# Optimization experiments

Measured on AMD Instinct MI355X. Metric: run time of the kernel, lower is better.

## Reference

```python
"""Hybrid bidirectional encoder layer (Hymba-style parallel head groups).

One trunk layer = macaron SwiGLU half-step -> parallel token mixing (banded
windowed GQA with sink logits + bidirectional chunkwise retention) through one
combined input projection and one output projection -> macaron SwiGLU
half-step; then a final RMSNorm. The same parameter arrays are applied to two
request groups:
  x_prompt (BATCH, SEQ, D_MODEL)         -> y_prompt (BATCH, SEQ, D_MODEL)
  x_sample (DEC_BATCH, DEC_SEQ, D_MODEL) -> y_sample (DEC_BATCH, DEC_SEQ, D_MODEL)
"""
import jax, jax.numpy as jnp
from jax import lax

D_MODEL = 1024
BATCH = 4
SEQ = 8192
DEPTH = 1
DEC_BATCH = 8
DEC_SEQ = 2048

MIX_WIDTH = D_MODEL
ATTN_WIDTH = MIX_WIDTH // 2
RET_WIDTH = MIX_WIDTH - ATTN_WIDTH
ATTN_HEAD_DIM = 64
N_ATTN_HEADS = ATTN_WIDTH // ATTN_HEAD_DIM
N_KV_HEADS = 2
GQA_GROUP = N_ATTN_HEADS // N_KV_HEADS
WINDOW = 128
ATTN_BLOCK = 128
ROT_DIM = ATTN_HEAD_DIM // 4
ROPE_THETA = 500000.0
RET_HEAD_DIM = 128
N_RET_HEADS = RET_WIDTH // RET_HEAD_DIM
RET_CHUNK = 128
RET_ROT_THETA = 10000.0
D_FF = 2816
EPS = 1e-6
NEG_BIG = -1e30
D_IN = (N_ATTN_HEADS * ATTN_HEAD_DIM + 2 * N_KV_HEADS * ATTN_HEAD_DIM
        + 4 * RET_WIDTH)


def _rmsnorm(x, g):
    xf = x.astype(jnp.float32)
    y = xf * lax.rsqrt(jnp.mean(xf * xf, axis=-1, keepdims=True) + EPS)
    return (y * g.astype(jnp.float32)).astype(x.dtype)


def _swiglu(x, w_gate, w_up, w_down):
    return (jax.nn.silu(x @ w_gate) * (x @ w_up)) @ w_down


def _rotate(x, cos, sin):
    half = x.shape[-1] // 2
    x1, x2 = x[..., :half], x[..., half:]
    return jnp.concatenate([x1 * cos - x2 * sin, x2 * cos + x1 * sin], axis=-1)


def _banded_sink_attention(q, k, v, sink):
    """q (B,S,Hq,d), k/v (B,S,Hkv,d), sink (Hq,). Each query attends to keys with
    |i-j| <= WINDOW plus a per-head sink logit in the softmax denominator."""
    B, S = q.shape[0], q.shape[1]
    C = ATTN_BLOCK
    NB = S // C
    d = ATTN_HEAD_DIM
    qb = q.reshape(B, NB, C, N_KV_HEADS, GQA_GROUP, d) * (d ** -0.5)
    pad = ((0, 0), (C, C), (0, 0), (0, 0))
    kp = jnp.pad(k, pad).reshape(B, NB + 2, C, N_KV_HEADS, d)
    vp = jnp.pad(v, pad).reshape(B, NB + 2, C, N_KV_HEADS, d)
    kw = jnp.concatenate([kp[:, :-2], kp[:, 1:-1], kp[:, 2:]], axis=2)
    vw = jnp.concatenate([vp[:, :-2], vp[:, 1:-1], vp[:, 2:]], axis=2)
    scores = jnp.einsum('bnqhgd,bnkhd->bnhgqk', qb, kw,
                        preferred_element_type=jnp.float32)
    qpos = jnp.arange(NB)[:, None] * C + jnp.arange(C)[None, :]
    kpos = jnp.arange(NB)[:, None] * C - C + jnp.arange(3 * C)[None, :]
    rel = kpos[:, None, :] - qpos[:, :, None]
    valid = (jnp.abs(rel) <= WINDOW) & (kpos >= 0)[:, None, :] & (kpos < S)[:, None, :]
    scores = jnp.where(valid[None, :, None, None], scores, NEG_BIG)
    sink_l = sink.astype(jnp.float32).reshape(N_KV_HEADS, GQA_GROUP)[None, None, :, :, None, None]
    m = jnp.maximum(jnp.max(scores, axis=-1, keepdims=True), sink_l)
    p = jnp.exp(scores - m)
    p = p / (jnp.sum(p, axis=-1, keepdims=True) + jnp.exp(sink_l - m))
    out = jnp.einsum('bnhgqk,bnkhd->bnqhgd', p.astype(v.dtype), vw)
    return out.reshape(B, S, N_ATTN_HEADS * d)


def _retention_one_direction(q, k, v, log_decay):
    """Chunkwise-recurrent retention, one direction (j <= i).
    q,k (B,H,S,dk), v (B,H,S,dv), log_decay (H,) negative. Returns float32 (B,H,S,dv)."""
    B, H, S, dk = q.shape
    dv = v.shape[-1]
    C = RET_CHUNK
    NC = S // C
    ld = log_decay.astype(jnp.float32)
    qc = q.astype(jnp.float32).reshape(B, H, NC, C, dk)
    kc = k.astype(jnp.float32).reshape(B, H, NC, C, dk)
    vc = v.astype(jnp.float32).reshape(B, H, NC, C, dv)
    idx = jnp.arange(C, dtype=jnp.float32)
    diff = idx[:, None] - idx[None, :]
    D = jnp.where(diff >= 0, jnp.exp(ld[:, None, None] * jnp.maximum(diff, 0.0)), 0.0)
    inner = jnp.einsum('bhnid,bhnjd->bhnij', qc, kc) * D[None, :, None]
    o_inner = jnp.einsum('bhnij,bhnje->bhnie', inner, vc)
    k_to_end = kc * jnp.exp(ld[:, None] * (C - 1.0 - idx))[None, :, None, :, None]
    kv_chunk = jnp.einsum('bhnjd,bhnje->nbhde', k_to_end, vc)
    chunk_decay = jnp.exp(ld * C)[None, :, None, None]

    def step(state, kv_n):
        return state * chunk_decay + kv_n, state

    _, states_prev = lax.scan(step, jnp.zeros((B, H, dk, dv), jnp.float32), kv_chunk)
    q_from_start = qc * jnp.exp(ld[:, None] * (idx + 1.0))[None, :, None, :, None]
    o_cross = jnp.einsum('bhnid,nbhde->bhnie', q_from_start, states_prev)
    return (o_inner + o_cross).reshape(B, H, S, dv)


def _layer(x, ffn1_norm, ffn1_w_gate, ffn1_w_up, ffn1_w_down, mix_norm, w_in,
           attn_sink, attn_out_norm, ret_log_decay_fwd, ret_log_decay_bwd, w_out,
           ffn2_norm, ffn2_w_gate, ffn2_w_up, ffn2_w_down):
    B, S, _ = x.shape
    h = x + 0.5 * _swiglu(_rmsnorm(x, ffn1_norm), ffn1_w_gate, ffn1_w_up, ffn1_w_down)

    u = _rmsnorm(h, mix_norm)
    proj = u @ w_in
    o1 = N_ATTN_HEADS * ATTN_HEAD_DIM
    o2 = o1 + N_KV_HEADS * ATTN_HEAD_DIM
    o3 = o2 + N_KV_HEADS * ATTN_HEAD_DIM
    o4 = o3 + RET_WIDTH
    o5 = o4 + RET_WIDTH
    o6 = o5 + RET_WIDTH
    aq, ak, av, rq, rk, rv, rg = jnp.split(proj, [o1, o2, o3, o4, o5, o6], axis=-1)

    pos = jnp.arange(S, dtype=jnp.float32)

    inv_a = ROPE_THETA ** (-jnp.arange(0, ROT_DIM, 2, dtype=jnp.float32) / ROT_DIM)
    ang_a = pos[:, None] * inv_a[None, :]
    cos_a = jnp.cos(ang_a)[None, :, None, :].astype(x.dtype)
    sin_a = jnp.sin(ang_a)[None, :, None, :].astype(x.dtype)
    aq = aq.reshape(B, S, N_ATTN_HEADS, ATTN_HEAD_DIM)
    ak = ak.reshape(B, S, N_KV_HEADS, ATTN_HEAD_DIM)
    av = av.reshape(B, S, N_KV_HEADS, ATTN_HEAD_DIM)
    aq = jnp.concatenate([_rotate(aq[..., :ROT_DIM], cos_a, sin_a), aq[..., ROT_DIM:]], axis=-1)
    ak = jnp.concatenate([_rotate(ak[..., :ROT_DIM], cos_a, sin_a), ak[..., ROT_DIM:]], axis=-1)
    attn_out = _rmsnorm(_banded_sink_attention(aq, ak, av, attn_sink), attn_out_norm)

    inv_r = RET_ROT_THETA ** (-jnp.linspace(0.0, 1.0, RET_HEAD_DIM // 2, dtype=jnp.float32))
    ang_r = pos[:, None] * inv_r[None, :]
    cos_r = jnp.cos(ang_r)[None, None].astype(x.dtype)
    sin_r = jnp.sin(ang_r)[None, None].astype(x.dtype)
    rq = rq.reshape(B, S, N_RET_HEADS, RET_HEAD_DIM).transpose(0, 2, 1, 3)
    rk = rk.reshape(B, S, N_RET_HEADS, RET_HEAD_DIM).transpose(0, 2, 1, 3)
    rv = rv.reshape(B, S, N_RET_HEADS, RET_HEAD_DIM).transpose(0, 2, 1, 3)
    rq = _rotate(rq, cos_r, sin_r)
    rk = _rotate(rk, cos_r, sin_r) * (RET_HEAD_DIM ** -0.5)
    ret_f = _retention_one_direction(rq, rk, rv, ret_log_decay_fwd)
    ret_b = jnp.flip(_retention_one_direction(jnp.flip(rq, 2), jnp.flip(rk, 2), jnp.flip(rv, 2),
                                              ret_log_decay_bwd), 2)
    ret = ret_f + ret_b
    mu = jnp.mean(ret, axis=-1, keepdims=True)
    var = jnp.mean(jnp.square(ret - mu), axis=-1, keepdims=True)
    ret = ((ret - mu) * lax.rsqrt(var + EPS)).astype(x.dtype)
    ret = ret.transpose(0, 2, 1, 3).reshape(B, S, RET_WIDTH)
    ret_out = jax.nn.silu(rg) * ret

    h = h + jnp.concatenate([attn_out, ret_out], axis=-1) @ w_out

    h = h + 0.5 * _swiglu(_rmsnorm(h, ffn2_norm), ffn2_w_gate, ffn2_w_up, ffn2_w_down)
    return h


def _trunk(x, ffn1_norm, ffn1_w_gate, ffn1_w_up, ffn1_w_down, mix_norm, w_in,
           attn_sink, attn_out_norm, ret_log_decay_fwd, ret_log_decay_bwd, w_out,
           ffn2_norm, ffn2_w_gate, ffn2_w_up, ffn2_w_down, final_norm):
    h = x
    for l in range(DEPTH):
        h = _layer(h, ffn1_norm[l], ffn1_w_gate[l], ffn1_w_up[l], ffn1_w_down[l],
                   mix_norm[l], w_in[l], attn_sink[l], attn_out_norm[l],
                   ret_log_decay_fwd[l], ret_log_decay_bwd[l], w_out[l],
                   ffn2_norm[l], ffn2_w_gate[l], ffn2_w_up[l], ffn2_w_down[l])
    return _rmsnorm(h, final_norm)


def setup_inputs(seed: int = 0) -> dict:
    key = jax.random.key(seed)
    ks = jax.random.split(key, 20)
    f32 = jnp.float32

    def w(k, shape, fan_in):
        return jax.random.normal(k, shape, f32) * (fan_in ** -0.5)

    def gain(k, shape):
        return 1.0 + 0.05 * jax.random.normal(k, shape, f32)

    base_decay = jnp.log1p(-jnp.exp2(-5.0 - jnp.arange(N_RET_HEADS, dtype=f32)))
    return {
        "x_prompt": jax.random.normal(ks[0], (BATCH, SEQ, D_MODEL), f32),
        "x_sample": jax.random.normal(ks[1], (DEC_BATCH, DEC_SEQ, D_MODEL), f32),
        "ffn1_norm": gain(ks[2], (DEPTH, D_MODEL)),
        "ffn1_w_gate": w(ks[3], (DEPTH, D_MODEL, D_FF), D_MODEL),
        "ffn1_w_up": w(ks[4], (DEPTH, D_MODEL, D_FF), D_MODEL),
        "ffn1_w_down": w(ks[5], (DEPTH, D_FF, D_MODEL), D_FF),
        "mix_norm": gain(ks[6], (DEPTH, D_MODEL)),
        "w_in": w(ks[7], (DEPTH, D_MODEL, D_IN), D_MODEL),
        "attn_sink": 0.5 * jax.random.normal(ks[8], (DEPTH, N_ATTN_HEADS), f32),
        "attn_out_norm": gain(ks[9], (DEPTH, ATTN_WIDTH)),
        "ret_log_decay_fwd": base_decay[None, :] * (1.0 + 0.05 * jax.random.normal(ks[10], (DEPTH, N_RET_HEADS), f32)),
        "ret_log_decay_bwd": base_decay[None, :] * (1.0 + 0.05 * jax.random.normal(ks[11], (DEPTH, N_RET_HEADS), f32)),
        "w_out": w(ks[12], (DEPTH, MIX_WIDTH, D_MODEL), MIX_WIDTH),
        "ffn2_norm": gain(ks[13], (DEPTH, D_MODEL)),
        "ffn2_w_gate": w(ks[14], (DEPTH, D_MODEL, D_FF), D_MODEL),
        "ffn2_w_up": w(ks[15], (DEPTH, D_MODEL, D_FF), D_MODEL),
        "ffn2_w_down": w(ks[16], (DEPTH, D_FF, D_MODEL), D_FF),
        "final_norm": gain(ks[17], (D_MODEL,)),
    }


def reference(x_prompt, x_sample, ffn1_norm, ffn1_w_gate, ffn1_w_up, ffn1_w_down,
              mix_norm, w_in, attn_sink, attn_out_norm, ret_log_decay_fwd,
              ret_log_decay_bwd, w_out, ffn2_norm, ffn2_w_gate, ffn2_w_up,
              ffn2_w_down, final_norm):
    y_prompt = _trunk(x_prompt, ffn1_norm, ffn1_w_gate, ffn1_w_up, ffn1_w_down, mix_norm,
                      w_in, attn_sink, attn_out_norm, ret_log_decay_fwd, ret_log_decay_bwd,
                      w_out, ffn2_norm, ffn2_w_gate, ffn2_w_up, ffn2_w_down, final_norm)
    y_sample = _trunk(x_sample, ffn1_norm, ffn1_w_gate, ffn1_w_up, ffn1_w_down, mix_norm,
                      w_in, attn_sink, attn_out_norm, ret_log_decay_fwd, ret_log_decay_bwd,
                      w_out, ffn2_norm, ffn2_w_gate, ffn2_w_up, ffn2_w_down, final_norm)
    return (y_prompt, y_sample)
```

## Files before the change

### kernel.hip

```cpp
#include <hip/hip_runtime.h>
#include <hip/hip_cooperative_groups.h>
#include <cstdio>
#include <cstdint>
namespace cg = cooperative_groups;
#ifndef DUP
#define DUP 0
#endif
#ifndef MK_CHAIN
#define MK_CHAIN 1
#endif
#ifndef MK_ONE_LAUNCH
#define MK_ONE_LAUNCH 1
#endif
namespace pg8 {
#define PG8_LAS __attribute__((address_space(3)))
typedef unsigned short bf16_t;
typedef short bf16x8 __attribute__((ext_vector_type(8)));
typedef float f32x4 __attribute__((ext_vector_type(4)));
typedef unsigned u32x4 __attribute__((ext_vector_type(4)));
constexpr int BM = 256, BK = 64, HALF = 128, HTB = HALF * BK * 2  , STAGE_BYTES = 8 * HTB, NXCD = 8, WGM = 8;

__host__ __device__ __forceinline__ int lds_byte(int r, int c) { const int st = (r >> 4) * 2 + (c >> 5), rr = r & 15, cc = c & 31, ob = rr * 64 + cc * 2; return st * 1024 + (ob ^ (((ob >> 9) & 1) << 5)); }
__host__ __device__ __forceinline__ void stage_rc(int b, int& R, int& C) { const int st = b / 1024, sb = b % 1024, swz = sb ^ (((sb >> 9) & 1) << 5); R = (st >> 1) * 16 + swz / 64; C = (st & 1) * 32 + (swz % 64) / 2; }
__host__ __device__ __forceinline__ int perm32(int rho) { const int n = rho >> 4, i = rho & 15; return 8 * (i >> 2) + 4 * n + (i & 3); }
// ... 189 lines not shown
}
template <bool SCALE> struct EpiSwiGLU {
    static constexpr bool PERM = true, AFTER_DRAIN = false;
    bf16_t* O; const float* ssq;
    __device__ __forceinline__ void operator()(const f32x4 (&acc)[2][2][4][2], const pg8::Unit& u, int wr, int wc, int fr, int fq) const {
        const int row0 = u.pm * 256 + wr * 64 + fr, col0 = u.pn * 128 + wc * 32 + 8 * fq;
        float rr[8]; if (SCALE) row_rstd8(ssq, row0, fq, rr);
#pragma unroll
        for (int ai = 0; ai < 2; ++ai)
#pragma unroll
            for (int m = 0; m < 4; ++m) {
                const int row = row0 + ai * 128 + m * 16;
                float r = 1.f; if (SCALE) r = rr[ai * 4 + m];
                const f32x4 g0 = acc[ai][0][m][0] * r, g1 = acc[ai][0][m][1] * r, u0 = acc[ai][1][m][0] * r, u1 = acc[ai][1][m][1] * r;
                u32x4 w;
                w.x = cvt_pk_bf16(silu_f(g0[0]) * u0[0], silu_f(g0[1]) * u0[1]); w.y = cvt_pk_bf16(silu_f(g0[2]) * u0[2], silu_f(g0[3]) * u0[3]);
                w.z = cvt_pk_bf16(silu_f(g1[0]) * u1[0], silu_f(g1[1]) * u1[1]); w.w = cvt_pk_bf16(silu_f(g1[2]) * u1[2], silu_f(g1[3]) * u1[3]);
                *(u32x4*)(O + (size_t)row * FF + col0) = w;
            }
    }
};
template <bool RB, bool OF, bool OB, bool WS> struct EpiResid {
    static constexpr bool PERM = true, AFTER_DRAIN = false;
    const float* res0; const float* res1; const bf16_t* resb; float* out; bf16_t* outb; float* ssq; float scale;
    __device__ __forceinline__ void operator()(const f32x4 (&acc)[2][2][4][2], const pg8::Unit& u, int wr, int wc, int fr, int fq) const {
        const int row0 = u.pm * 256 + wr * 64 + fr, col0 = u.pn * 256 + wc * 32 + 8 * fq;
        const float* rb = (u.pm * 256 < TP) ? res0 : res1;
#pragma unroll
        for (int ai = 0; ai < 2; ++ai)
#pragma unroll
            for (int mp = 0; mp < 2; ++mp) {
                f32x4 x[2][2][2];
// ... 90 lines not shown
        for (int ai = 0; ai < 2; ++ai)
#pragma unroll
            for (int m = 0; m < 4; ++m) {
                const int row = row0 + ai * 128 + m * 16; const float* xp = xch + (size_t)row * 16 + 4 * fq;
                float s = (__hip_atomic_load(xp + 0, __ATOMIC_RELAXED, __HIP_MEMORY_SCOPE_AGENT) + __hip_atomic_load(xp + 1, __ATOMIC_RELAXED, __HIP_MEMORY_SCOPE_AGENT))
                        + (__hip_atomic_load(xp + 2, __ATOMIC_RELAXED, __HIP_MEMORY_SCOPE_AGENT) + __hip_atomic_load(xp + 3, __ATOMIC_RELAXED, __HIP_MEMORY_SCOPE_AGENT));
                s += __shfl_xor(s, 16); s += __shfl_xor(s, 32);
                const float rstd = __builtin_amdgcn_rsqf(s * (1.0f / 1024.0f) + EPS);
#pragma unroll
                for (int bj = 0; bj < 2; ++bj) { const size_t off = (size_t)row * D + col0 + bj * 128;
                    *(f32x4*)(out + off) = A[ai][bj][m][0] * rstd * g[bj][0]; *(f32x4*)(out + off + 4) = A[ai][bj][m][1] * rstd * g[bj][1]; }
            }
    }
};

__device__ __forceinline__ void p0_item(const float* W, int ldw, int sc, const float* gain, int gain_lim, bf16_t* WT, int K, int n0, int k0, LAS float* scr, int lane) {
    float wv[32];
#pragma unroll
    for (int i = 0; i < 32; ++i) { const int k = k0 + 2 * i + (lane >> 5); wv[i] = W[(size_t)k * ldw + sc]; }
#pragma unroll
    for (int i = 0; i < 32; ++i) { const int kk = 2 * i + (lane >> 5), k = k0 + kk; float v = wv[i]; if (gain && k < gain_lim) v *= gain[k]; scr[kk * 33 + (lane & 31)] = v; }
    asm volatile("s_waitcnt lgkmcnt(0)" ::: "memory");
    const int c = lane & 7;
#pragma unroll
    for (int j = 0; j < 4; ++j) { const int n = (lane >> 3) + 8 * j; const LAS float* s = scr + (8 * c) * 33 + n;
        u32x4 o; o.x = pk2(s[0 * 33], s[1 * 33]); o.y = pk2(s[2 * 33], s[3 * 33]); o.z = pk2(s[4 * 33], s[5 * 33]); o.w = pk2(s[6 * 33], s[7 * 33]);
        *(u32x4*)(WT + (size_t)(n0 + n) * K + k0 + 8 * c) = o; }
    asm volatile("s_waitcnt lgkmcnt(0)" ::: "memory");
}
__device__ __forceinline__ int win_srccol(int n) {
    if (n < 640) { const int p = n & 63; if (p < 16) return (n - p) + ((p & 3) | ((p & 4) << 1) | ((p & 8) >> 1)); return n; }
    if (n >= 768 && n < 1792) { const int p = (n - 768) & 127, q = p >> 3, nn = (p >> 2) & 1, j = p & 3; return (n - p) + nn * 64 + 4 * q + j; }
    return n;
}
__device__ __forceinline__ void p0_prologue(const Params& p, LAS unsigned char* lds, int G) {
    const int tid = threadIdx.x, lane = tid & 63, wave = tid >> 6;
    LAS float* scr = (LAS float*)(lds + wave * 16384);
    const int gw = blockIdx.x * 8 + wave, NGW = G * 8;
    constexpr int I_GU = 16 * 176, I_D = 44 * 32, I_IN = 16 * 88, I_OUT = 16 * 32;
    constexpr int NITEMS = 2 * I_GU + 2 * I_D + I_IN + I_OUT;
    for (int it = gw; it < NITEMS; it += NGW) {
        int r = it;
        if (r < 2 * I_GU) {
            const int which = r / I_GU; r -= which * I_GU; const int nb = r % 176, kb = r / 176, n0 = nb * 32;
            const int pn = n0 >> 8, q = n0 & 255, bj = q >> 7, hid = pn * 128 + (q & 127) + (lane & 31);
            const float* W = which == 0 ? (bj ? p.in[4] : p.in[3]) : (bj ? p.in[15] : p.in[14]);
            p0_item(W, FF, hid, which == 0 ? nullptr : p.in[13], 1 << 30, (bf16_t*)(p.ws + (which == 0 ? WS_WGU1 : WS_WGU2)), D, n0, kb * 64, scr, lane); continue; }
        r -= 2 * I_GU;
        if (r < 2 * I_D) {
            const int which = r / I_D; r -= which * I_D; const int nb = r % 32, kb = r / 32, n0 = nb * 32;
            p0_item(which == 0 ? p.in[5] : p.in[16], D, n0 + (lane & 31), nullptr, 0, (bf16_t*)(p.ws + (which == 0 ? WS_WD1 : WS_WD2)), FF, n0, kb * 64, scr, lane); continue; }
        r -= 2 * I_D;
        if (r < I_IN) { const int nb = r % 88, kb = r / 88, n0 = nb * 32;
            p0_item(p.in[7], DIN, win_srccol(n0 + (lane & 31)), p.in[6], 1 << 30, (bf16_t*)(p.ws + WS_WIN), D, n0, kb * 64, scr, lane); continue; }
        r -= I_IN;
        { const int nb = r % 32, kb = r / 32, n0 = nb * 32;
            p0_item(p.in[12], D, n0 + (lane & 31), p.in[9], 512, (bf16_t*)(p.ws + WS_WOUT), D, n0, kb * 64, scr, lane); }
    }
    bf16_t* XN = (bf16_t*)(p.ws + WS_ACTA);
    const f32x4* gp = (const f32x4*)p.in[2] + lane;
    for (int rb = gw * 4; rb < T; rb += NGW * 4) {
        f32x4 v[4][4]; float s[4];
// ... 83 lines not shown
                mx = fmaxf(mx, __shfl_xor(mx, 16)); mx = fmaxf(mx, __shfl_xor(mx, 32));
                const float alpha = fexp(mrow[m] - mx); mrow[m] = mx; float ps = 0.f; const float mxl = mx * 1.4426950408889634f;
#pragma unroll
                for (int n = 0; n < 4; ++n) {
                    f32x4 pvv;
#pragma unroll
                    for (int e = 0; e < 4; ++e) { pvv[e] = __builtin_amdgcn_exp2f(s[n][e] * 1.4426950408889634f - mxl); ps += pvv[e]; }
                    u32x2 w; w.x = cvt_pk_bf16(pvv[0], pvv[1]); w.y = cvt_pk_bf16(pvv[2], pvv[3]);
                    *(LAS u32x2*)(Pl + (16 * m + fr) * 72 + 16 * n + 4 * fq) = w;
                    o[m][n] = o[m][n] * alpha;
                }
                ps += __shfl_xor(ps, 16); ps += __shfl_xor(ps, 32);
                lrow[m] = lrow[m] * alpha + ps;
            }
            asm volatile("s_waitcnt lgkmcnt(0)" ::: "memory");
            {
#pragma unroll
                for (int k = 0; k < 2; ++k) {
                    bf16x8 pa[4], vb[4];
#pragma unroll
                    for (int m = 0; m < 4; ++m) pa[m] = LDS16(Pl + (16 * m + fr) * 72 + 32 * k + 8 * fq);
#pragma unroll
                    for (int n = 0; n < 4; ++n) vb[n] = tr_frag(Vl + (kvh * 64 + 32 * k) * 72 + trb + 16 * n, 72);
#pragma unroll
                    for (int n = 0; n < 4; ++n)
#pragma unroll
                        for (int m = 0; m < 4; ++m) o[m][n] = MMA16(vb[n], pa[m], o[m][n]);
                }
            }
        }
#pragma unroll
        for (int m = 0; m < 4; ++m) { const float inv = 1.0f / lrow[m]; float ss = 0.f;
#pragma unroll
            for (int n = 0; n < 4; ++n) { o[m][n] = o[m][n] * inv; ss += (o[m][n][0] * o[m][n][0] + o[m][n][1] * o[m][n][1]) + (o[m][n][2] * o[m][n][2] + o[m][n][3] * o[m][n][3]); }
            ss += __shfl_xor(ss, 16); ss += __shfl_xor(ss, 32);
            if (fq == 0) stat[h * 64 + 16 * m + fr] = ss; }
        __syncthreads();
#pragma unroll
        for (int m = 0; m < 4; ++m) { float tot = 0.f;
#pragma unroll
            for (int hh = 0; hh < 8; ++hh) tot += stat[hh * 64 + 16 * m + fr];
            const float rn = __builtin_amdgcn_rsqf(tot * (1.0f / 512.0f) + EPS);
#pragma unroll
// ... 28 lines not shown
            for (int q = 0; q < 4; ++q) { const float k0 = bf2f((unsigned short)(kw[q] & 0xffffu)), k1 = bf2f((unsigned short)(kw[q] >> 16)); fo[q] = cvt_pk_bf16(k0 * wf, k1 * wf); bo[q] = cvt_pk_bf16(k0 * wb, k1 * wb); }
            of.x = fo[0]; of.y = fo[1]; of.z = fo[2]; of.w = fo[3]; ob.x = bo[0]; ob.y = bo[1]; ob.z = bo[2]; ob.w = bo[3];
            *(LAS u32x4*)(Vl + tok * 136 + sdch * 8) = pv[i]; *(LAS u32x4*)(Kf + tok * 136 + sdch * 8) = of; *(LAS u32x4*)(Kb + tok * 136 + sdch * 8) = ob;
        }
        __syncthreads();
        if (unit + G < (T / 128) * 4) R1_ISSUE(unit + G);
        const int dir = wave >> 2, mt0 = (wave & 3) * 2; LAS bf16_t* Kx = dir ? Kb : Kf;
        f32x4 acc[2][8];
#pragma unroll
        for (int mi = 0; mi < 2; ++mi)
#pragma unroll
            for (int n = 0; n < 8; ++n) acc[mi][n] = (f32x4){0.f, 0.f, 0.f, 0.f};
#pragma unroll
        for (int k = 0; k < 4; ++k) {
            const bf16x8 a0 = tr_frag(Vl + 32 * k * 136 + trb + (mt0 + 0) * 16, 136), a1 = tr_frag(Vl + 32 * k * 136 + trb + (mt0 + 1) * 16, 136);
            bf16x8 bf[8];
#pragma unroll
            for (int n = 0; n < 8; ++n) bf[n] = tr_frag(Kx + 32 * k * 136 + trb + 16 * n, 136);
#pragma unroll
            for (int n = 0; n < 8; ++n) { acc[0][n] = MMA16(bf[n], a0, acc[0][n]); acc[1][n] = MMA16(bf[n], a1, acc[1][n]); }
        }
        bf16_t* dst = kvbuf + ((size_t)(c * 4 + h) * 2 + dir) * 16384;
#pragma unroll
        for (int mi = 0; mi < 2; ++mi)
#pragma unroll
            for (int n = 0; n < 8; ++n) { u32x2 w; w.x = cvt_pk_bf16(acc[mi][n][0], acc[mi][n][1]); w.y = cvt_pk_bf16(acc[mi][n][2], acc[mi][n][3]);
                *(u32x2*)(dst + ((mt0 + mi) * 16 + fr) * 128 + 16 * n + 4 * fq) = w; }
    }
#undef R1_ISSUE
}

__device__ __forceinline__ void ret_scan_phase(const Params& p, int G) {
    bf16_t* kvbuf = (bf16_t*)p.out;
    const int nthr = G * NTHR;
    for (int t = blockIdx.x * NTHR + threadIdx.x; t < 131072; t += nthr) {
// ... 53 lines not shown
        }
        __syncthreads();
        u32x4 sfr[4], sbr[4];
        {
            const bf16_t* sf = kvbuf + ((size_t)(c * 4 + h) * 2) * 16384 + stok * 128 + sdch * 8;
#pragma unroll
            for (int i = 0; i < 4; ++i) { sfr[i] = *(const u32x4*)(sf + i * 32 * 128); sbr[i] = *(const u32x4*)(sf + 16384 + i * 32 * 128); }
        }
        bf16x8 qa[4];
#pragma unroll
        for (int k = 0; k < 4; ++k) qa[k] = LDS16(Ql + il * 136 + 32 * k + 8 * fq);
        f32x4 o1[8];
        {
            f32x4 s[8];
#pragma unroll
            for (int n = 0; n < 8; ++n) s[n] = (f32x4){0.f, 0.f, 0.f, 0.f};
#pragma unroll
            for (int k = 0; k < 4; ++k) {
#pragma unroll
                for (int nh = 0; nh < 2; ++nh) { bf16x8 bf[4];
#pragma unroll
                    for (int n = 0; n < 4; ++n) bf[n] = LDS16(Kl + (16 * (4 * nh + n) + fr) * 136 + 32 * k + 8 * fq);
#pragma unroll
                    for (int n = 0; n < 4; ++n) s[4 * nh + n] = MMA16(bf[n], qa[k], s[4 * nh + n]); }
            }
#pragma unroll
            for (int n = 0; n < 8; ++n) { f32x4 pvv;
#pragma unroll
                for (int e = 0; e < 4; ++e) { const int j = 16 * n + 4 * fq + e, dlt = il - j; const float mk = dlt > 0 ? fexp(ldf * (float)dlt) : (dlt < 0 ? fexp(ldb * (float)(-dlt)) : 2.0f); pvv[e] = s[n][e] * mk; }
                u32x2 w; w.x = cvt_pk_bf16(pvv[0], pvv[1]); w.y = cvt_pk_bf16(pvv[2], pvv[3]);
                *(LAS u32x2*)(Pl + il * 136 + 16 * n + 4 * fq) = w; }
            asm volatile("s_waitcnt lgkmcnt(0)" ::: "memory");
            bf16x8 pa[4];
#pragma unroll
            for (int k = 0; k < 4; ++k) pa[k] = LDS16(Pl + il * 136 + 32 * k + 8 * fq);
#pragma unroll
            for (int n = 0; n < 8; ++n) o1[n] = (f32x4){0.f, 0.f, 0.f, 0.f};
#pragma unroll
            for (int k = 0; k < 4; ++k) {
#pragma unroll
                for (int nh = 0; nh < 2; ++nh) { bf16x8 bf[4];
#pragma unroll
                    for (int n = 0; n < 4; ++n) bf[n] = tr_frag(Vl + 32 * k * 136 + trb + 16 * (4 * nh + n), 136);
#pragma unroll
                    for (int n = 0; n < 4; ++n) o1[4 * nh + n] = MMA16(bf[n], pa[k], o1[4 * nh + n]); }
            }
        }
        __syncthreads();
#pragma unroll
        for (int i = 0; i < 4; ++i) { const int dv = stok + 32 * i; *(LAS u32x4*)(Kl + dv * 136 + sdch * 8) = sfr[i]; *(LAS u32x4*)(Pl + dv * 136 + sdch * 8) = sbr[i]; }
        __syncthreads();
        if (unit + G < (T / 128) * 4) R3_ISSUE(unit + G);
        u32x2 gv[8];
        { const bf16_t* gsrc = proj + (size_t)(row0 + il) * DIN + 2304 + h * 128 + 4 * fq;
#pragma unroll
            for (int n = 0; n < 8; ++n) gv[n] = *(const u32x2*)(gsrc + 16 * n); }
        {
            const float ef = fexp(ldf * (float)(il + 1)), eb = fexp(ldb * (float)(128 - il));
#pragma unroll
            for (int pass = 0; pass < 2; ++pass) {
                const LAS bf16_t* St = pass ? Pl : Kl; const float ew = pass ? eb : ef;
#pragma unroll
                for (int nh = 0; nh < 2; ++nh) {
                    f32x4 a[4];
#pragma unroll
                    for (int n = 0; n < 4; ++n) a[n] = (f32x4){0.f, 0.f, 0.f, 0.f};
#pragma unroll
                    for (int k = 0; k < 4; ++k) {
                        bf16x8 bf[4];
#pragma unroll
                        for (int n = 0; n < 4; ++n) bf[n] = LDS16(St + (16 * (4 * nh + n) + fr) * 136 + 32 * k + 8 * fq);
#pragma unroll
                        for (int n = 0; n < 4; ++n) a[n] = MMA16(bf[n], qa[k], a[n]);
                    }
#pragma unroll
                    for (int n = 0; n < 4; ++n) o1[4 * nh + n] = o1[4 * nh + n] + a[n] * ew;
                }
            }
        }
        float sm = 0.f;
#pragma unroll
        for (int n = 0; n < 8; ++n) sm += (o1[n][0] + o1[n][1]) + (o1[n][2] + o1[n][3]);
        sm += __shfl_xor(sm, 16); sm += __shfl_xor(sm, 32);
        const float mu = sm * (1.0f / 128.0f); float sq = 0.f;
#pragma unroll
        for (int n = 0; n < 8; ++n) { o1[n] = o1[n] - mu; sq += (o1[n][0] * o1[n][0] + o1[n][1] * o1[n][1]) + (o1[n][2] * o1[n][2] + o1[n][3] * o1[n][3]); }
        sq += __shfl_xor(sq, 16); sq += __shfl_xor(sq, 32);
        const float rs = __builtin_amdgcn_rsqf(sq * (1.0f / 128.0f) + EPS);
        bf16_t* dst = mix + (size_t)(row0 + il) * D + 512 + h * 128 + 4 * fq;
#pragma unroll
        for (int n = 0; n < 8; ++n) { const u32x2 g = gv[n];
            const float g0 = bf2f((unsigned short)(g.x & 0xffffu)), g1 = bf2f((unsigned short)(g.x >> 16)), g2 = bf2f((unsigned short)(g.y & 0xffffu)), g3 = bf2f((unsigned short)(g.y >> 16));
            u32x2 w; w.x = cvt_pk_bf16(silu_f(g0) * o1[n][0] * rs, silu_f(g1) * o1[n][1] * rs); w.y = cvt_pk_bf16(silu_f(g2) * o1[n][2] * rs, silu_f(g3) * o1[n][3] * rs);
// ... 71 lines not shown
            const unsigned tg = og / nx;
            if (og + 1u == (tg + 1u) * nx) xb_add(&bar[XB_TOPGEN], 1u);
            else XB_SPIN(xb_ld(&bar[XB_TOPGEN]) == tg, bar);
            __builtin_amdgcn_fence(__ATOMIC_ACQUIRE, "agent");
            xb_add(&bar[XB_XGEN(b.x)], 1u);
            asm volatile("s_waitcnt vmcnt(0)" ::: "memory");
        } else {
            XB_SPIN(xb_ld(&bar[XB_XGEN(b.x)]) == gen, bar);
            __builtin_amdgcn_fence(__ATOMIC_ACQUIRE, "agent");
            asm volatile("s_waitcnt vmcnt(0)" ::: "memory");
        }
    }
    __syncthreads();
}

struct ChainOrder : pg8::StaticOrder {
    const unsigned* ready; unsigned need; unsigned* donew;
    __device__ __forceinline__ void a_ready(const pg8::Unit& u) const {
        if (ready) {
            if (threadIdx.x < 64) {
                unsigned spins = 0;
                while ((unsigned)__builtin_amdgcn_readfirstlane(__hip_atomic_load(ready + 64 * u.pm, __ATOMIC_RELAXED, __HIP_MEMORY_SCOPE_AGENT)) < need) { if (++spins > (1u << 22)) break; __builtin_amdgcn_s_sleep(2); }
                asm volatile("s_waitcnt vmcnt(0)" ::: "memory");
            }
            asm volatile("" ::: "memory"); __builtin_amdgcn_s_barrier(); asm volatile("" ::: "memory");
        }
    }
    mutable int pend;
    __device__ __forceinline__ void done(const pg8::Unit& u) const {
        if (donew) { if (pend >= 0 && (threadIdx.x & 63) == 0) __hip_atomic_fetch_add(donew + 64 * pend, 1u, __ATOMIC_RELAXED, __HIP_MEMORY_SCOPE_AGENT); pend = u.pm; }
    }
    __device__ __forceinline__ void flush() const {
        if (donew && pend >= 0) { asm volatile("s_waitcnt vmcnt(0)" ::: "memory"); if ((threadIdx.x & 63) == 0) __hip_atomic_fetch_add(donew + 64 * pend, 1u, __ATOMIC_RELAXED, __HIP_MEMORY_SCOPE_AGENT); pend = -1; }
    }
};

constexpr int NPHASE = 11;
__global__ void __launch_bounds__(NTHR, 2) mk_fwd(Params p) {
    extern __shared__ __attribute__((aligned(16))) unsigned char lds_raw[];
    LAS unsigned char* lds = (LAS unsigned char*)lds_raw;
    const int G = gridDim.x, lo = p.ph_lo, hi = p.ph_hi;
    cg::grid_group grid = cg::this_grid();
#define IN(k) (lo <= (k) && (k) < hi)
    volatile LAS unsigned* bst = (volatile LAS unsigned*)(lds + 147392);
    if (threadIdx.x == 0) { bst[0] = 0u; bst[1] = 0u; }
    __syncthreads();
    XcdBarrier xbar = xcd_barrier_post((unsigned*)(p.ws + WS_TABR) + 192 * 64, bst);
    unsigned* rankw = (unsigned*)(p.ws + WS_TABR) + 192 * 64 + 3584;
    if (threadIdx.x == 0) { const unsigned x = xb_xcc_id() & 7u; const unsigned r = __hip_atomic_fetch_add(rankw + 8 * x, 1u, __ATOMIC_RELAXED, __HIP_MEMORY_SCOPE_AGENT); bst[2] = r * 8u + x; }
    if (p.ph_lo < -1000) grid.sync();
#define SEAM(k) do { if (IN(k) && IN((k) + 1)) xcd_barrier(xbar); } while (0)
    bf16_t* ACTA = (bf16_t*)(p.ws + WS_ACTA); bf16_t* ACTB = (bf16_t*)(p.ws + WS_ACTB); bf16_t* HID = (bf16_t*)(p.ws + WS_HID);
    float* SSQ = (float*)(p.ws + WS_SSQ);
    if (IN(0)) { p0_prologue(p, lds, G); if (DUP & 1) { __syncthreads(); p0_prologue(p, lds, G); } }
    SEAM(0);
    int vc = (int)blockIdx.x; bool chain_ok = false;
    if (IN(0) && IN(1) && G == 256) {
        if (threadIdx.x == 0) { unsigned ok = 1u; for (int j = 0; j < 8; ++j) ok &= (__hip_atomic_load(rankw + 8 * j, __ATOMIC_RELAXED, __HIP_MEMORY_SCOPE_AGENT) == 32u) ? 1u : 0u; bst[3] = ok; }
        __syncthreads();
        if (bst[3]) { vc = (int)bst[2]; chain_ok = (MK_CHAIN != 0); }
    }
    unsigned* rdy = (unsigned*)(p.ws + WS_TABR) + 192 * 64 + 4096;
#define RDY(k) (rdy + (k) * 12288)
#define CHAIN_SEAM(k) do { if (chain_ok) { __builtin_amdgcn_fence(__ATOMIC_ACQUIRE, "agent"); asm volatile("s_waitcnt vmcnt(0)" ::: "memory"); __syncthreads(); } else SEAM(k); } while (0)
    if (IN(1)) {
        pg8::Gemm g{ACTA, (const bf16_t*)(p.ws + WS_WGU1), T, 2 * FF, D}; ChainOrder S; S.init(T, 2 * FF, G, vc); S.ready = nullptr; S.need = 0u; S.donew = chain_ok ? RDY(0) : nullptr; S.pend = -1;
        EpiSwiGLU<false> E{HID, nullptr};
        pg8::gemm_phase<EpiSwiGLU<false>, ChainOrder, PG8_ALIGN, PG8_SP2>(lds, g, S, E); S.flush();
    }
    CHAIN_SEAM(1);
    if (IN(2)) {
        pg8::Gemm g{HID, (const bf16_t*)(p.ws + WS_WD1), T, D, FF}; ChainOrder S; S.init(T, D, G, vc); S.ready = chain_ok ? RDY(0) : nullptr; S.need = 176u; S.donew = chain_ok ? RDY(1) : nullptr; S.pend = -1;
        EpiResid<false, false, true, true> E{p.in[0], p.in[1] - (size_t)TP * D, nullptr, nullptr, ACTA, SSQ, 0.5f};
        pg8::gemm_phase<EpiResid<false, false, true, true>, ChainOrder, PG8_ALIGN, PG8_SP2>(lds, g, S, E); S.flush();
    }
    CHAIN_SEAM(2);
    if (IN(3)) {
        pg8::Gemm g{ACTA, (const bf16_t*)(p.ws + WS_WIN), T, DIN, D}; ChainOrder S; S.init(T, DIN, G, vc); S.ready = chain_ok ? RDY(1) : nullptr; S.need = 32u; S.donew = nullptr; S.pend = -1;
        EpiProj E{HID, SSQ};
        pg8::gemm_phase<EpiProj, ChainOrder, PG8_ALIGN, PG8_SP2>(lds, g, S, E);
    }
    SEAM(3);
    if (IN(4)) { attn_phase(p, lds, G); ret_kv_phase(p, lds, G); if (DUP & 2) { attn_phase(p, lds, G); } if (DUP & 4) { ret_kv_phase(p, lds, G); } }
    SEAM(4);
    if (IN(5)) { ret_scan_phase(p, G); }
    SEAM(5);
    if (IN(6)) { ret_out_phase(p, lds, G); if (DUP & 8) { ret_out_phase(p, lds, G); } }
    SEAM(6);
    if (IN(7)) {
        __syncthreads();
        pg8::Gemm g{ACTB, (const bf16_t*)(p.ws + WS_WOUT), T, D, D}; ChainOrder S; S.init(T, D, G, vc); S.ready = nullptr; S.need = 0u; S.donew = chain_ok ? RDY(2) : nullptr; S.pend = -1;
        EpiResid<true, false, true, true> E{nullptr, nullptr, ACTA, nullptr, ACTA, SSQ, 1.0f};
        pg8::gemm_phase<EpiResid<true, false, true, true>, ChainOrder, PG8_ALIGN, PG8_SP2>(lds, g, S, E); S.flush();
    }
    CHAIN_SEAM(7);
    if (IN(8)) {
        pg8::Gemm g{ACTA, (const bf16_t*)(p.ws + WS_WGU2), T, 2 * FF, D}; ChainOrder S; S.init(T, 2 * FF, G, vc); S.ready = chain_ok ? RDY(2) : nullptr; S.need = 32u; S.donew = chain_ok ? RDY(3) : nullptr; S.pend = -1;
        EpiSwiGLU<true> E{HID, SSQ};
        pg8::gemm_phase<EpiSwiGLU<true>, ChainOrder, PG8_ALIGN, PG8_SP2>(lds, g, S, E); S.flush();
    }
    CHAIN_SEAM(8);
    const bool fused_final = (G == 256) && IN(10);
    if (IN(9)) {
        pg8::Gemm g{HID, (const bf16_t*)(p.ws + WS_WD2), T, D, FF}; ChainOrder S; S.init(T, D, G, vc); S.ready = chain_ok ? RDY(3) : nullptr; S.need = 176u; S.donew = nullptr; S.pend = -1;
        if (fused_final) { EpiFinal E{ACTA, p.out, SSQ, (unsigned*)(p.ws + WS_TABR), p.in[17]};
            pg8::gemm_phase<EpiFinal, ChainOrder, PG8_ALIGN, PG8_SP2>(lds, g, S, E); }
        else { EpiResid<true, true, false, false> E{nullptr, nullptr, ACTA, p.out, nullptr, nullptr, 0.5f};
            pg8::gemm_phase<EpiResid<true, true, false, false>, ChainOrder, PG8_ALIGN, PG8_SP2>(lds, g, S, E); }
    }
    if (!fused_final) { SEAM(9); if (IN(10)) { final_norm_phase(p, G); } }
#undef IN
#undef SEAM
}

extern "C" void kernel_launch(void* const* d_in, const int* in_sizes, int n_in, void* d_out, int out_size, void* d_ws, size_t ws_size, hipStream_t stream) {
    static int grid = 0;
    if (grid == 0) {
        if (n_in != 18 || out_size != T * D || ws_size < WS_END) { fprintf(stderr, "kernel_launch: unexpected shapes (n_in %d, out %d, ws %zu)\n", n_in, out_size, ws_size); grid = -1; return; }
        int dev = 0, cus = 0, per_cu = 0;
        if (hipGetDevice(&dev) != hipSuccess || hipDeviceGetAttribute(&cus, hipDeviceAttributeMultiprocessorCount, dev) != hipSuccess) { grid = -1; return; }
        if (hipFuncSetAttribute((const void*)mk_fwd, hipFuncAttributeMaxDynamicSharedMemorySize, LDS_BYTES) != hipSuccess) { fprintf(stderr, "kernel_launch: hipFuncSetAttribute failed\n"); grid = -1; return; }
        if (hipOccupancyMaxActiveBlocksPerMultiprocessor(&per_cu, (const void*)mk_fwd, NTHR, LDS_BYTES) != hipSuccess || per_cu < 1) { fprintf(stderr, "kernel_launch: occupancy query says %d\n", per_cu); per_cu = 1; }
        (void)hipGetLastError();
        grid = cus;
    }
    if (grid < 0) return;
    if (hipMemsetAsync((unsigned char*)d_ws + WS_TABR, 0, (192 * 64 + 4096 + 4 * 12288) * 4, stream) != hipSuccess) { fprintf(stderr, "kernel_launch: memset of the control words failed\n"); return; }
    Params a{};
    for (int i = 0; i < 18; ++i) a.in[i] = (const float*)d_in[i];
    a.out = (float*)d_out; a.ws = (unsigned char*)d_ws;
#if MK_ONE_LAUNCH
    a.ph_lo = 0; a.ph_hi = NPHASE;
    void* args[] = {&a};
    hipError_t e = hipLaunchCooperativeKernel((const void*)mk_fwd, dim3(grid), dim3(NTHR), args, LDS_BYTES, stream);
    if (e != hipSuccess) fprintf(stderr, "kernel_launch: cooperative launch failed: %s (grid %d)\n", hipGetErrorString(e), grid);
#else
    for (int ph = 0; ph < NPHASE; ++ph) { a.ph_lo = ph; a.ph_hi = ph + 1; hipLaunchKernelGGL(mk_fwd, dim3(grid), dim3(NTHR), LDS_BYTES, stream, a); }
#endif
}
```

Before: 2.274 ms.

## Drop per-row chain signaling, fold SwiGLU exp scale into weights, reorder MMA loops

Removes the ChainOrder ready/done counters between the FFN and projection GEMM phases and goes back to full grid-wide seams. This drops spin-waits and atomics but loses the overlap between consecutive phases. It also pre-scales the gate weights by log2(e) and the up weights by ln2 during weight conversion, so SwiGLU can use native exp2 and rcp. Several attention and retention MMA loops are reordered to load fragments just before use, which cuts register pressure at some cost to load batching.

```diff
diff --git a/kernel.hip b/kernel.hip
--- a/kernel.hip
+++ b/kernel.hip
@@ -5,9 +5,6 @@
 namespace cg = cooperative_groups;
 #ifndef DUP
 #define DUP 0
-#endif
-#ifndef MK_CHAIN
-#define MK_CHAIN 1
 #endif
 #ifndef MK_ONE_LAUNCH
 #define MK_ONE_LAUNCH 1
@@ -227,8 +224,10 @@
                 float r = 1.f; if (SCALE) r = rr[ai * 4 + m];
                 const f32x4 g0 = acc[ai][0][m][0] * r, g1 = acc[ai][0][m][1] * r, u0 = acc[ai][1][m][0] * r, u1 = acc[ai][1][m][1] * r;
                 u32x4 w;
-                w.x = cvt_pk_bf16(silu_f(g0[0]) * u0[0], silu_f(g0[1]) * u0[1]); w.y = cvt_pk_bf16(silu_f(g0[2]) * u0[2], silu_f(g0[3]) * u0[3]);
-                w.z = cvt_pk_bf16(silu_f(g1[0]) * u1[0], silu_f(g1[1]) * u1[1]); w.w = cvt_pk_bf16(silu_f(g1[2]) * u1[2], silu_f(g1[3]) * u1[3]);
+                f32x4 h0, h1;
+#pragma unroll
+                for (int j = 0; j < 4; ++j) { h0[j] = g0[j] * u0[j] * __builtin_amdgcn_rcpf(1.0f + __builtin_amdgcn_exp2f(-g0[j])); h1[j] = g1[j] * u1[j] * __builtin_amdgcn_rcpf(1.0f + __builtin_amdgcn_exp2f(-g1[j])); }
+                w.x = cvt_pk_bf16(h0[0], h0[1]); w.y = cvt_pk_bf16(h0[2], h0[3]); w.z = cvt_pk_bf16(h1[0], h1[1]); w.w = cvt_pk_bf16(h1[2], h1[3]);
                 *(u32x4*)(O + (size_t)row * FF + col0) = w;
             }
     }
@@ -349,12 +348,12 @@
     }
 };
 
-__device__ __forceinline__ void p0_item(const float* W, int ldw, int sc, const float* gain, int gain_lim, bf16_t* WT, int K, int n0, int k0, LAS float* scr, int lane) {
+__device__ __forceinline__ void p0_item(const float* W, int ldw, int sc, const float* gain, int gain_lim, bf16_t* WT, int K, int n0, int k0, LAS float* scr, int lane, float cs = 1.0f) {
     float wv[32];
 #pragma unroll
     for (int i = 0; i < 32; ++i) { const int k = k0 + 2 * i + (lane >> 5); wv[i] = W[(size_t)k * ldw + sc]; }
 #pragma unroll
-    for (int i = 0; i < 32; ++i) { const int kk = 2 * i + (lane >> 5), k = k0 + kk; float v = wv[i]; if (gain && k < gain_lim) v *= gain[k]; scr[kk * 33 + (lane & 31)] = v; }
+    for (int i = 0; i < 32; ++i) { const int kk = 2 * i + (lane >> 5), k = k0 + kk; float v = wv[i] * cs; if (gain && k < gain_lim) v *= gain[k]; scr[kk * 33 + (lane & 31)] = v; }
     asm volatile("s_waitcnt lgkmcnt(0)" ::: "memory");
     const int c = lane & 7;
 #pragma unroll
@@ -380,7 +379,7 @@
             const int which = r / I_GU; r -= which * I_GU; const int nb = r % 176, kb = r / 176, n0 = nb * 32;
             const int pn = n0 >> 8, q = n0 & 255, bj = q >> 7, hid = pn * 128 + (q & 127) + (lane & 31);
             const float* W = which == 0 ? (bj ? p.in[4] : p.in[3]) : (bj ? p.in[15] : p.in[14]);
-            p0_item(W, FF, hid, which == 0 ? nullptr : p.in[13], 1 << 30, (bf16_t*)(p.ws + (which == 0 ? WS_WGU1 : WS_WGU2)), D, n0, kb * 64, scr, lane); continue; }
+            p0_item(W, FF, hid, which == 0 ? nullptr : p.in[13], 1 << 30, (bf16_t*)(p.ws + (which == 0 ? WS_WGU1 : WS_WGU2)), D, n0, kb * 64, scr, lane, bj ? 0.6931471805599453f : 1.4426950408889634f); continue; }
         r -= 2 * I_GU;
         if (r < 2 * I_D) {
             const int which = r / I_D; r -= which * I_D; const int nb = r % 32, kb = r / 32, n0 = nb * 32;
@@ -494,19 +493,12 @@
                 lrow[m] = lrow[m] * alpha + ps;
             }
             asm volatile("s_waitcnt lgkmcnt(0)" ::: "memory");
-            {
-#pragma unroll
-                for (int k = 0; k < 2; ++k) {
-                    bf16x8 pa[4], vb[4];
-#pragma unroll
-                    for (int m = 0; m < 4; ++m) pa[m] = LDS16(Pl + (16 * m + fr) * 72 + 32 * k + 8 * fq);
-#pragma unroll
-                    for (int n = 0; n < 4; ++n) vb[n] = tr_frag(Vl + (kvh * 64 + 32 * k) * 72 + trb + 16 * n, 72);
-#pragma unroll
-                    for (int n = 0; n < 4; ++n)
-#pragma unroll
-                        for (int m = 0; m < 4; ++m) o[m][n] = MMA16(vb[n], pa[m], o[m][n]);
-                }
+#pragma unroll
+            for (int n = 0; n < 4; ++n) {
+                const bf16x8 b0 = tr_frag(Vl + kvh * 64 * 72 + trb + 16 * n, 72), b1 = tr_frag(Vl + (kvh * 64 + 32) * 72 + trb + 16 * n, 72);
+#pragma unroll
+                for (int m = 0; m < 4; ++m) { const bf16x8 a0 = LDS16(Pl + (16 * m + fr) * 72 + 8 * fq), a1 = LDS16(Pl + (16 * m + fr) * 72 + 32 + 8 * fq);
+                    o[m][n] = MMA16(b0, a0, o[m][n]); o[m][n] = MMA16(b1, a1, o[m][n]); }
             }
         }
 #pragma unroll
@@ -565,11 +557,8 @@
 #pragma unroll
         for (int k = 0; k < 4; ++k) {
             const bf16x8 a0 = tr_frag(Vl + 32 * k * 136 + trb + (mt0 + 0) * 16, 136), a1 = tr_frag(Vl + 32 * k * 136 + trb + (mt0 + 1) * 16, 136);
-            bf16x8 bf[8];
-#pragma unroll
-            for (int n = 0; n < 8; ++n) bf[n] = tr_frag(Kx + 32 * k * 136 + trb + 16 * n, 136);
-#pragma unroll
-            for (int n = 0; n < 8; ++n) { acc[0][n] = MMA16(bf[n], a0, acc[0][n]); acc[1][n] = MMA16(bf[n], a1, acc[1][n]); }
+#pragma unroll
+            for (int n = 0; n < 8; ++n) { const bf16x8 b = tr_frag(Kx + 32 * k * 136 + trb + 16 * n, 136); acc[0][n] = MMA16(b, a0, acc[0][n]); acc[1][n] = MMA16(b, a1, acc[1][n]); }
         }
         bf16_t* dst = kvbuf + ((size_t)(c * 4 + h) * 2 + dir) * 16384;
 #pragma unroll
@@ -653,16 +642,9 @@
         {
             f32x4 s[8];
 #pragma unroll
-            for (int n = 0; n < 8; ++n) s[n] = (f32x4){0.f, 0.f, 0.f, 0.f};
-#pragma unroll
-            for (int k = 0; k < 4; ++k) {
-#pragma unroll
-                for (int nh = 0; nh < 2; ++nh) { bf16x8 bf[4];
-#pragma unroll
-                    for (int n = 0; n < 4; ++n) bf[n] = LDS16(Kl + (16 * (4 * nh + n) + fr) * 136 + 32 * k + 8 * fq);
-#pragma unroll
-                    for (int n = 0; n < 4; ++n) s[4 * nh + n] = MMA16(bf[n], qa[k], s[4 * nh + n]); }
-            }
+            for (int n = 0; n < 8; ++n) { s[n] = (f32x4){0.f, 0.f, 0.f, 0.f};
+#pragma unroll
+                for (int k = 0; k < 4; ++k) s[n] = MMA16(LDS16(Kl + (16 * n + fr) * 136 + 32 * k + 8 * fq), qa[k], s[n]); }
 #pragma unroll
             for (int n = 0; n < 8; ++n) { f32x4 pvv;
 #pragma unroll
@@ -674,16 +656,9 @@
 #pragma unroll
             for (int k = 0; k < 4; ++k) pa[k] = LDS16(Pl + il * 136 + 32 * k + 8 * fq);
 #pragma unroll
-            for (int n = 0; n < 8; ++n) o1[n] = (f32x4){0.f, 0.f, 0.f, 0.f};
-#pragma unroll
-            for (int k = 0; k < 4; ++k) {
-#pragma unroll
-                for (int nh = 0; nh < 2; ++nh) { bf16x8 bf[4];
-#pragma unroll
-                    for (int n = 0; n < 4; ++n) bf[n] = tr_frag(Vl + 32 * k * 136 + trb + 16 * (4 * nh + n), 136);
-#pragma unroll
-                    for (int n = 0; n < 4; ++n) o1[4 * nh + n] = MMA16(bf[n], pa[k], o1[4 * nh + n]); }
-            }
+            for (int n = 0; n < 8; ++n) { o1[n] = (f32x4){0.f, 0.f, 0.f, 0.f};
+#pragma unroll
+                for (int k = 0; k < 4; ++k) o1[n] = MMA16(tr_frag(Vl + 32 * k * 136 + trb + 16 * n, 136), pa[k], o1[n]); }
         }
         __syncthreads();
 #pragma unroll
@@ -697,25 +672,10 @@
         {
             const float ef = fexp(ldf * (float)(il + 1)), eb = fexp(ldb * (float)(128 - il));
 #pragma unroll
-            for (int pass = 0; pass < 2; ++pass) {
-                const LAS bf16_t* St = pass ? Pl : Kl; const float ew = pass ? eb : ef;
-#pragma unroll
-                for (int nh = 0; nh < 2; ++nh) {
-                    f32x4 a[4];
-#pragma unroll
-                    for (int n = 0; n < 4; ++n) a[n] = (f32x4){0.f, 0.f, 0.f, 0.f};
-#pragma unroll
-                    for (int k = 0; k < 4; ++k) {
-                        bf16x8 bf[4];
-#pragma unroll
-                        for (int n = 0; n < 4; ++n) bf[n] = LDS16(St + (16 * (4 * nh + n) + fr) * 136 + 32 * k + 8 * fq);
-#pragma unroll
-                        for (int n = 0; n < 4; ++n) a[n] = MMA16(bf[n], qa[k], a[n]);
-                    }
-#pragma unroll
-                    for (int n = 0; n < 4; ++n) o1[4 * nh + n] = o1[4 * nh + n] + a[n] * ew;
-                }
-            }
+            for (int n = 0; n < 8; ++n) { f32x4 a = (f32x4){0.f, 0.f, 0.f, 0.f}, b = (f32x4){0.f, 0.f, 0.f, 0.f};
+#pragma unroll
+                for (int k = 0; k < 4; ++k) { a = MMA16(LDS16(Kl + (16 * n + fr) * 136 + 32 * k + 8 * fq), qa[k], a); b = MMA16(LDS16(Pl + (16 * n + fr) * 136 + 32 * k + 8 * fq), qa[k], b); }
+                o1[n] = o1[n] + a * ef + b * eb; }
         }
         float sm = 0.f;
 #pragma unroll
@@ -817,27 +777,6 @@
     __syncthreads();
 }
 
-struct ChainOrder : pg8::StaticOrder {
-    const unsigned* ready; unsigned need; unsigned* donew;
-    __device__ __forceinline__ void a_ready(const pg8::Unit& u) const {
-        if (ready) {
-            if (threadIdx.x < 64) {
-                unsigned spins = 0;
-                while ((unsigned)__builtin_amdgcn_readfirstlane(__hip_atomic_load(ready + 64 * u.pm, __ATOMIC_RELAXED, __HIP_MEMORY_SCOPE_AGENT)) < need) { if (++spins > (1u << 22)) break; __builtin_amdgcn_s_sleep(2); }
-                asm volatile("s_waitcnt vmcnt(0)" ::: "memory");
-            }
-            asm volatile("" ::: "memory"); __builtin_amdgcn_s_barrier(); asm volatile("" ::: "memory");
-        }
-    }
-    mutable int pend;
-    __device__ __forceinline__ void done(const pg8::Unit& u) const {
-        if (donew) { if (pend >= 0 && (threadIdx.x & 63) == 0) __hip_atomic_fetch_add(donew + 64 * pend, 1u, __ATOMIC_RELAXED, __HIP_MEMORY_SCOPE_AGENT); pend = u.pm; }
-    }
-    __device__ __forceinline__ void flush() const {
-        if (donew && pend >= 0) { asm volatile("s_waitcnt vmcnt(0)" ::: "memory"); if ((threadIdx.x & 63) == 0) __hip_atomic_fetch_add(donew + 64 * pend, 1u, __ATOMIC_RELAXED, __HIP_MEMORY_SCOPE_AGENT); pend = -1; }
-    }
-};
-
 constexpr int NPHASE = 11;
 __global__ void __launch_bounds__(NTHR, 2) mk_fwd(Params p) {
     extern __shared__ __attribute__((aligned(16))) unsigned char lds_raw[];
@@ -857,31 +796,30 @@
     float* SSQ = (float*)(p.ws + WS_SSQ);
     if (IN(0)) { p0_prologue(p, lds, G); if (DUP & 1) { __syncthreads(); p0_prologue(p, lds, G); } }
     SEAM(0);
-    int vc = (int)blockIdx.x; bool chain_ok = false;
+    int vc = (int)blockIdx.x;
     if (IN(0) && IN(1) && G == 256) {
         if (threadIdx.x == 0) { unsigned ok = 1u; for (int j = 0; j < 8; ++j) ok &= (__hip_atomic_load(rankw + 8 * j, __ATOMIC_RELAXED, __HIP_MEMORY_SCOPE_AGENT) == 32u) ? 1u : 0u; bst[3] = ok; }
         __syncthreads();
-        if (bst[3]) { vc = (int)bst[2]; chain_ok = (MK_CHAIN != 0); }
-    }
-    unsigned* rdy = (unsigned*)(p.ws + WS_TABR) + 192 * 64 + 4096;
-#define RDY(k) (rdy + (k) * 12288)
-#define CHAIN_SEAM(k) do { if (chain_ok) { __builtin_amdgcn_fence(__ATOMIC_ACQUIRE, "agent"); asm volatile("s_waitcnt vmcnt(0)" ::: "memory"); __syncthreads(); } else SEAM(k); } while (0)
+        if (bst[3]) vc = (int)bst[2];
+    }
     if (IN(1)) {
-        pg8::Gemm g{ACTA, (const bf16_t*)(p.ws + WS_WGU1), T, 2 * FF, D}; ChainOrder S; S.init(T, 2 * FF, G, vc); S.ready = nullptr; S.need = 0u; S.donew = chain_ok ? RDY(0) : nullptr; S.pend = -1;
+        pg8::Gemm g{ACTA, (const bf16_t*)(p.ws + WS_WGU1), T, 2 * FF, D}; pg8::StaticOrder S; S.init(T, 2 * FF, G, vc);
         EpiSwiGLU<false> E{HID, nullptr};
-        pg8::gemm_phase<EpiSwiGLU<false>, ChainOrder, PG8_ALIGN, PG8_SP2>(lds, g, S, E); S.flush();
-    }
-    CHAIN_SEAM(1);
+        pg8::gemm_phase<EpiSwiGLU<false>, pg8::StaticOrder, PG8_ALIGN, PG8_SP2>(lds, g, S, E);
+        if (DUP & 16) { __syncthreads(); pg8::gemm_phase<EpiSwiGLU<false>, pg8::StaticOrder, PG8_ALIGN, PG8_SP2>(lds, g, S, E); }
+    }
+    SEAM(1);
     if (IN(2)) {
-        pg8::Gemm g{HID, (const bf16_t*)(p.ws + WS_WD1), T, D, FF}; ChainOrder S; S.init(T, D, G, vc); S.ready = chain_ok ? RDY(0) : nullptr; S.need = 176u; S.donew = chain_ok ? RDY(1) : nullptr; S.pend = -1;
+        pg8::Gemm g{HID, (const bf16_t*)(p.ws + WS_WD1), T, D, FF}; pg8::StaticOrder S; S.init(T, D, G, vc);
         EpiResid<false, false, true, true> E{p.in[0], p.in[1] - (size_t)TP * D, nullptr, nullptr, ACTA, SSQ, 0.5f};
-        pg8::gemm_phase<EpiResid<false, false, true, true>, ChainOrder, PG8_ALIGN, PG8_SP2>(lds, g, S, E); S.flush();
-    }
-    CHAIN_SEAM(2);
+        pg8::gemm_phase<EpiResid<false, false, true, true>, pg8::StaticOrder, PG8_ALIGN, PG8_SP2>(lds, g, S, E);
+    }
+    SEAM(2);
     if (IN(3)) {
-        pg8::Gemm g{ACTA, (const bf16_t*)(p.ws + WS_WIN), T, DIN, D}; ChainOrder S; S.init(T, DIN, G, vc); S.ready = chain_ok ? RDY(1) : nullptr; S.need = 32u; S.donew = nullptr; S.pend = -1;
+        pg8::Gemm g{ACTA, (const bf16_t*)(p.ws + WS_WIN), T, DIN, D}; pg8::StaticOrder S; S.init(T, DIN, G, vc);
         EpiProj E{HID, SSQ};
-        pg8::gemm_phase<EpiProj, ChainOrder, PG8_ALIGN, PG8_SP2>(lds, g, S, E);
+        pg8::gemm_phase<EpiProj, pg8::StaticOrder, PG8_ALIGN, PG8_SP2>(lds, g, S, E);
+        if (DUP & 32) { __syncthreads(); pg8::gemm_phase<EpiProj, pg8::StaticOrder, PG8_ALIGN, PG8_SP2>(lds, g, S, E); }
     }
     SEAM(3);
     if (IN(4)) { attn_phase(p, lds, G); ret_kv_phase(p, lds, G); if (DUP & 2) { attn_phase(p, lds, G); } if (DUP & 4) { ret_kv_phase(p, lds, G); } }
@@ -892,24 +830,24 @@
     SEAM(6);
     if (IN(7)) {
         __syncthreads();
-        pg8::Gemm g{ACTB, (const bf16_t*)(p.ws + WS_WOUT), T, D, D}; ChainOrder S; S.init(T, D, G, vc); S.ready = nullptr; S.need = 0u; S.donew = chain_ok ? RDY(2) : nullptr; S.pend = -1;
+        pg8::Gemm g{ACTB, (const bf16_t*)(p.ws + WS_WOUT), T, D, D}; pg8::StaticOrder S; S.init(T, D, G, vc);
         EpiResid<true, false, true, true> E{nullptr, nullptr, ACTA, nullptr, ACTA, SSQ, 1.0f};
-        pg8::gemm_phase<EpiResid<true, false, true, true>, ChainOrder, PG8_ALIGN, PG8_SP2>(lds, g, S, E); S.flush();
-    }
-    CHAIN_SEAM(7);
+        pg8::gemm_phase<EpiResid<true, false, true, true>, pg8::StaticOrder, PG8_ALIGN, PG8_SP2>(lds, g, S, E);
+    }
+    SEAM(7);
     if (IN(8)) {
-        pg8::Gemm g{ACTA, (const bf16_t*)(p.ws + WS_WGU2), T, 2 * FF, D}; ChainOrder S; S.init(T, 2 * FF, G, vc); S.ready = chain_ok ? RDY(2) : nullptr; S.need = 32u; S.donew = chain_ok ? RDY(3) : nullptr; S.pend = -1;
+        pg8::Gemm g{ACTA, (const bf16_t*)(p.ws + WS_WGU2), T, 2 * FF, D}; pg8::StaticOrder S; S.init(T, 2 * FF, G, vc);
         EpiSwiGLU<true> E{HID, SSQ};
-        pg8::gemm_phase<EpiSwiGLU<true>, ChainOrder, PG8_ALIGN, PG8_SP2>(lds, g, S, E); S.flush();
-    }
-    CHAIN_SEAM(8);
+        pg8::gemm_phase<EpiSwiGLU<true>, pg8::StaticOrder, PG8_ALIGN, PG8_SP2>(lds, g, S, E);
+    }
+    SEAM(8);
     const bool fused_final = (G == 256) && IN(10);
     if (IN(9)) {
-        pg8::Gemm g{HID, (const bf16_t*)(p.ws + WS_WD2), T, D, FF}; ChainOrder S; S.init(T, D, G, vc); S.ready = chain_ok ? RDY(3) : nullptr; S.need = 176u; S.donew = nullptr; S.pend = -1;
+        pg8::Gemm g{HID, (const bf16_t*)(p.ws + WS_WD2), T, D, FF}; pg8::StaticOrder S; S.init(T, D, G, vc);
         if (fused_final) { EpiFinal E{ACTA, p.out, SSQ, (unsigned*)(p.ws + WS_TABR), p.in[17]};
-            pg8::gemm_phase<EpiFinal, ChainOrder, PG8_ALIGN, PG8_SP2>(lds, g, S, E); }
+            pg8::gemm_phase<EpiFinal, pg8::StaticOrder, PG8_ALIGN, PG8_SP2>(lds, g, S, E); }
         else { EpiResid<true, true, false, false> E{nullptr, nullptr, ACTA, p.out, nullptr, nullptr, 0.5f};
-            pg8::gemm_phase<EpiResid<true, true, false, false>, ChainOrder, PG8_ALIGN, PG8_SP2>(lds, g, S, E); }
+            pg8::gemm_phase<EpiResid<true, true, false, false>, pg8::StaticOrder, PG8_ALIGN, PG8_SP2>(lds, g, S, E); }
     }
     if (!fused_final) { SEAM(9); if (IN(10)) { final_norm_phase(p, G); } }
 #undef IN
@@ -928,7 +866,7 @@
         grid = cus;
     }
     if (grid < 0) return;
-    if (hipMemsetAsync((unsigned char*)d_ws + WS_TABR, 0, (192 * 64 + 4096 + 4 * 12288) * 4, stream) != hipSuccess) { fprintf(stderr, "kernel_launch: memset of the control words failed\n"); return; }
+    if (hipMemsetAsync((unsigned char*)d_ws + WS_TABR, 0, (192 * 64 + 4096) * 4, stream) != hipSuccess) { fprintf(stderr, "kernel_launch: memset of the control words failed\n"); return; }
     Params a{};
     for (int i = 0; i < 18; ++i) a.in[i] = (const float*)d_in[i];
     a.out = (float*)d_out; a.ws = (unsigned char*)d_ws;
```

Result: no change. 2.269 ms (-0.2%).
